# Kernel optimization log

Measured on AMD Instinct MI355X. Metric: run time of the kernel, lower is better.

## Reference

```python
import jax, jax.numpy as jnp
from jax import lax

D_MODEL = 1024
BATCH = 2
SEQ = 8192
DEPTH = 1
DEC_BATCH = 32
DEC_SEQ = 16

CHUNK = 64
N_META = 16
NORM_EPS = 1e-6
RW_HEADS = 16
RW_HEAD_DIM = 64
RW_WIDTH = RW_HEADS * RW_HEAD_DIM
RW_DECAY_RANK = 64
RW_A_RANK = 64
RW_SHIFT_WIDTH = 3 * RW_WIDTH + RW_DECAY_RANK + RW_A_RANK
RW_GN_EPS = 64e-5
GD_HEADS = 8
GD_HEAD_DIM = 128
GD_WIDTH = GD_HEADS * GD_HEAD_DIM
GD_CONV = 4
GD_CONV_WIDTH = 3 * GD_WIDTH
N_BRANCH = 2
OFF_RW_SHIFT = 0
OFF_RW_GATE = OFF_RW_SHIFT + RW_SHIFT_WIDTH
OFF_GD_CONV = OFF_RW_GATE + RW_WIDTH
OFF_GD_BETA = OFF_GD_CONV + GD_CONV_WIDTH
OFF_GD_ALPHA = OFF_GD_BETA + GD_HEADS
OFF_GD_GATE = OFF_GD_ALPHA + GD_HEADS
OFF_MERGE = OFF_GD_GATE + GD_WIDTH
PROJ_WIDTH = OFF_MERGE + N_BRANCH * D_MODEL


def rmsnorm(x, gain, eps=NORM_EPS):
    xf = x.astype(jnp.float32)
    y = xf * lax.rsqrt(jnp.mean(xf * xf, axis=-1, keepdims=True) + eps)
    return (y * gain.astype(jnp.float32)).astype(x.dtype)


def l2norm(x, eps=1e-6):
    return x * lax.rsqrt(jnp.sum(x * x, axis=-1, keepdims=True) + eps)


def _heads(t, n_heads):
    return t.reshape(t.shape[:-1] + (n_heads, -1))


def rwkv7_branch(xs, gate, S0, p):
    B, T, _ = xs.shape
    f32 = jnp.float32
    xs = xs.astype(f32)
    r, k, v, wl, al = jnp.split(xs, [RW_WIDTH, 2 * RW_WIDTH, 3 * RW_WIDTH, 3 * RW_WIDTH + RW_DECAY_RANK], axis=-1)
    w_log = -jax.nn.softplus(-(p['rw_w0'] + jnp.tanh(wl) @ p['rw_w2'])) - 0.5
    decay = jnp.exp(-jnp.exp(w_log))
    a = jax.nn.sigmoid(p['rw_a0'] + al @ p['rw_a2'])
    kk = l2norm(_heads(k * p['rw_k_k'], RW_HEADS))
    k = k * (1.0 + (a - 1.0) * p['rw_k_a'])
    r, k, v, decay, a = (_heads(t, RW_HEADS) for t in (r, k, v, decay, a))

    def step(S, inp):
        r_t, w_t, k_t, v_t, a_t, b_t = inp
        sa = jnp.einsum('bhvk,bhk->bhv', S, a_t)
        S = S * w_t[:, :, None, :] + sa[..., None] * b_t[:, :, None, :] + v_t[..., None] * k_t[:, :, None, :]
        return S, jnp.einsum('bhvk,bhk->bhv', S, r_t)

    time_major = lambda t: jnp.moveaxis(t, 1, 0)
    S, y = lax.scan(step, S0.astype(f32), tuple(time_major(t) for t in (r, decay, k, v, -kk, kk * a)))
    y = jnp.moveaxis(y, 0, 1)
    mean = jnp.mean(y, axis=-1, keepdims=True)
    var = jnp.mean(jnp.square(y - mean), axis=-1, keepdims=True)
    y = ((y - mean) * lax.rsqrt(var + RW_GN_EPS)).reshape(B, T, RW_WIDTH) * p['rw_ln_w'] + p['rw_ln_b']
    bonus = jnp.sum(r * k * p['rw_r_k'], axis=-1, keepdims=True) * v
    y = (y + bonus.reshape(B, T, RW_WIDTH)) * jax.nn.silu(gate.astype(f32))
    return y, S


def gdn_chunk(S, inp):
    q, k, v, g, beta = inp
    L = q.shape[1]
    q, k, v = (jnp.swapaxes(t, 1, 2) for t in (q, k, v))
    g, beta = jnp.swapaxes(g, 1, 2), jnp.swapaxes(beta, 1, 2)
    G = jnp.cumsum(g, axis=-1)
    idx = jnp.arange(L)
    incl = idx[:, None] >= idx[None, :]
    strict = idx[:, None] > idx[None, :]
    decay = jnp.exp(jnp.where(incl, G[..., :, None] - G[..., None, :], -jnp.inf))
    kk = jnp.einsum('bhik,bhjk->bhij', k, k)
    A = jnp.eye(L, dtype=jnp.float32) + jnp.where(strict, beta[..., :, None] * decay * kk, 0.0)
    rhs = jnp.concatenate([(beta * jnp.exp(G))[..., None] * k, beta[..., None] * v], axis=-1)
    sol = lax.linalg.triangular_solve(A, rhs, left_side=True, lower=True, unit_diagonal=True)
    W, U = sol[..., :GD_HEAD_DIM], sol[..., GD_HEAD_DIM:]
    delta = U - jnp.einsum('bhik,bhkv->bhiv', W, S)
    qk = jnp.einsum('bhik,bhjk->bhij', q, k) * decay
    o = jnp.exp(G)[..., None] * jnp.einsum('bhik,bhkv->bhiv', q, S) + jnp.einsum('bhij,bhjv->bhiv', qk, delta)
    G_last = G[..., -1:]
    S_new = jnp.exp(G_last)[..., None] * S + jnp.einsum('bhjk,bhjv->bhkv', k * jnp.exp(G_last - G)[..., None], delta)
    return S_new, jnp.swapaxes(o, 1, 2)


def gdn_sequence(S, q, k, v, g, beta, n_lead):
    B = q.shape[0]
    outs = []
    if n_lead:
        S, o = gdn_chunk(S, tuple(t[:, :n_lead] for t in (q, k, v, g, beta)))
        outs.append(o)
    rest = [t[:, n_lead:] for t in (q, k, v, g, beta)]
    T = rest[0].shape[1]
    L = min(CHUNK, T)
    n = T // L
    to_blocks = lambda t: jnp.moveaxis(t.reshape((B, n, L) + t.shape[2:]), 1, 0)
    S, o = lax.scan(gdn_chunk, S, tuple(to_blocks(t) for t in rest))
    outs.append(jnp.moveaxis(o, 0, 1).reshape((B, T) + o.shape[3:]))
    return jnp.concatenate(outs, axis=1), S


def gdn_branch(conv_in, conv_prev, beta_logit, alpha_logit, gate, S0, n_lead, p):
    B, T, _ = conv_in.shape
    f32 = jnp.float32
    xp = jnp.concatenate([conv_prev.astype(conv_in.dtype), conv_in], axis=1)
    w = p['gd_conv_w']
    conv = sum(w[i] * xp[:, i:i + T] for i in range(GD_CONV))
    conv_new = xp[:, T:]
    act = jax.nn.silu(conv.astype(f32))
    q, k, v = (_heads(t, GD_HEADS) for t in jnp.split(act, 3, axis=-1))
    q = l2norm(q) * GD_HEAD_DIM ** -0.5
    k = l2norm(k)
    beta = jax.nn.sigmoid(beta_logit.astype(f32))
    g = -jnp.exp(p['gd_a_log'].astype(f32)) * jax.nn.softplus(alpha_logit.astype(f32) + p['gd_dt_bias'])
    o, S = gdn_sequence(S0.astype(f32), q, k, v, g, beta, n_lead)
    o = rmsnorm(o, p['gd_norm_w']).reshape(B, T, GD_WIDTH) * jax.nn.silu(gate.astype(f32))
    return o, conv_new, S


def trunk_layer(h, n_lead, shift_prev, conv_prev, s_rw, s_gd, p):
    B, T, _ = h.shape
    xn = rmsnorm(h, p['norm_pre'])
    proj = xn @ p['w_in']
    ps = proj[..., OFF_RW_SHIFT:OFF_RW_GATE]
    prev = jnp.concatenate([shift_prev[:, None, :].astype(ps.dtype), ps[:, :-1]], axis=1)
    xs = ps + p['rw_mu'] * (prev - ps)
    y_rw, s_rw_new = rwkv7_branch(xs, proj[..., OFF_RW_GATE:OFF_GD_CONV], s_rw, p)
    y_gd, conv_new, s_gd_new = gdn_branch(proj[..., OFF_GD_CONV:OFF_GD_BETA], conv_prev,
                                          proj[..., OFF_GD_BETA:OFF_GD_ALPHA], proj[..., OFF_GD_ALPHA:OFF_GD_GATE],
                                          proj[..., OFF_GD_GATE:OFF_MERGE], s_gd, n_lead, p)
    gates = jax.nn.sigmoid(proj[..., OFF_MERGE:].astype(jnp.float32)).reshape(B, T, N_BRANCH, D_MODEL)
    merged = gates[..., 0, :] * (y_rw @ p['w_out_a']) + gates[..., 1, :] * (y_gd @ p['w_out_b'])
    out = (merged @ p['w_out']).astype(h.dtype)
    h = h + rmsnorm(out, p['norm_post'])
    dt = h.dtype
    return h, (ps[:, -1].astype(dt), s_rw_new.astype(dt), conv_new.astype(dt), s_gd_new.astype(dt))


def setup_inputs(seed: int = 0) -> dict:
    key = jax.random.key(seed)
    ks = iter(jax.random.split(key, 32))
    nrm = lambda shape, s: jax.random.normal(next(ks), shape, jnp.float32) * s
    unif = lambda shape, lo, hi: jax.random.uniform(next(ks), shape, jnp.float32, lo, hi)
    Ly = (DEPTH,)
    return {
        'x_prompt': nrm((BATCH, SEQ, D_MODEL), 1.0),
        'x_sample': nrm((DEC_BATCH, DEC_SEQ, D_MODEL), 1.0),
        'state_rwkv_shift': nrm(Ly + (DEC_BATCH, RW_SHIFT_WIDTH), 1.0),
        'state_rwkv_wkv': nrm(Ly + (DEC_BATCH, RW_HEADS, RW_HEAD_DIM, RW_HEAD_DIM), 0.3),
        'state_gdn_conv': nrm(Ly + (DEC_BATCH, GD_CONV - 1, GD_CONV_WIDTH), 1.0),
        'state_gdn_ssm': nrm(Ly + (DEC_BATCH, GD_HEADS, GD_HEAD_DIM, GD_HEAD_DIM), 0.1),
        'meta_tokens': nrm((N_META, D_MODEL), 1.0),
        'norm_pre': 1.0 + nrm(Ly + (D_MODEL,), 0.05),
        'w_in': nrm(Ly + (D_MODEL, PROJ_WIDTH), D_MODEL ** -0.5),
        'rw_mu': unif(Ly + (RW_SHIFT_WIDTH,), 0.0, 1.0),
        'rw_w0': nrm(Ly + (RW_WIDTH,), 0.5),
        'rw_w2': nrm(Ly + (RW_DECAY_RANK, RW_WIDTH), RW_DECAY_RANK ** -0.5),
        'rw_a0': nrm(Ly + (RW_WIDTH,), 0.5),
        'rw_a2': nrm(Ly + (RW_A_RANK, RW_WIDTH), RW_A_RANK ** -0.5),
        'rw_k_k': 0.85 + nrm(Ly + (RW_WIDTH,), 0.05),
        'rw_k_a': 1.0 + nrm(Ly + (RW_WIDTH,), 0.05),
        'rw_r_k': nrm(Ly + (RW_HEADS, RW_HEAD_DIM), 0.1),
        'rw_ln_w': 1.0 + nrm(Ly + (RW_WIDTH,), 0.05),
        'rw_ln_b': nrm(Ly + (RW_WIDTH,), 0.02),
        'gd_conv_w': nrm(Ly + (GD_CONV, GD_CONV_WIDTH), GD_CONV ** -0.5),
        'gd_a_log': jnp.log(unif(Ly + (GD_HEADS,), 1.0, 8.0)),
        'gd_dt_bias': nrm(Ly + (GD_HEADS,), 0.5) - 2.0,
        'gd_norm_w': 1.0 + nrm(Ly + (GD_HEAD_DIM,), 0.05),
        'w_out_a': nrm(Ly + (RW_WIDTH, D_MODEL), RW_WIDTH ** -0.5),
        'w_out_b': nrm(Ly + (GD_WIDTH, D_MODEL), GD_WIDTH ** -0.5),
        'w_out': nrm(Ly + (D_MODEL, D_MODEL), D_MODEL ** -0.5),
        'norm_post': 1.0 + nrm(Ly + (D_MODEL,), 0.05),
    }


def reference(x_prompt, x_sample, state_rwkv_shift, state_rwkv_wkv, state_gdn_conv, state_gdn_ssm,
              meta_tokens, norm_pre, w_in, rw_mu, rw_w0, rw_w2, rw_a0, rw_a2, rw_k_k, rw_k_a, rw_r_k,
              rw_ln_w, rw_ln_b, gd_conv_w, gd_a_log, gd_dt_bias, gd_norm_w, w_out_a, w_out_b, w_out, norm_post):
    Bp = x_prompt.shape[0]
    dtp = x_prompt.dtype
    meta = jnp.broadcast_to(meta_tokens.astype(dtp)[None], (Bp, N_META, D_MODEL))
    hp = jnp.concatenate([meta, x_prompt], axis=1)
    hs = x_sample
# ... rest of the reference not shown
```

## Files before the change

kernel.hip:

```cpp
#include <hip/hip_runtime.h>
#include <hip/hip_cooperative_groups.h>
#include <stdint.h>
#include <stdio.h>
namespace cg = cooperative_groups;

typedef unsigned short bf16_t;
typedef _Float16 f16;
using bf16x8 = __attribute__((ext_vector_type(8))) short;
using f32x4 = __attribute__((ext_vector_type(4))) float;
using u32x4 = __attribute__((ext_vector_type(4))) unsigned int;
using f16x2 = __attribute__((ext_vector_type(2))) _Float16;
using f16x4 = __attribute__((ext_vector_type(4))) _Float16;
using f16x8 = __attribute__((ext_vector_type(8))) _Float16;

#define DM 1024
#define PW 10384
#define VW 10496
#define PJW 6400
#define GTW 4096
#define NSEG 16
#define TS 512
#define M0 1568
#define MP0 1664
#define M1 1024
#define SLOT_ROWS 3712
#define GT_ROWS 4736
#define NSCAN 256
#define C_GDC 3200
#define C_BETA 6272
#define C_ALPHA 6280
#define G_RW 0
#define G_GD 1024
#define G_MA 2048
#define G_MB 3072
#define RWS_ROWB 16384
#define GDS_HB 784
#define GDS_ROWB 6272

struct Params {
  const float *x_prompt, *x_sample, *st_shift, *st_wkv, *st_conv, *st_ssm, *meta, *norm_pre, *w_in, *rw_mu, *rw_w0,
      *rw_w2, *rw_a0, *rw_a2, *rw_k_k, *rw_k_a, *rw_r_k, *rw_ln_w, *rw_ln_b, *gd_conv_w, *gd_a_log, *gd_dt_bias,
      *gd_norm_w, *w_out_a, *w_out_b, *w_out, *norm_post;
  float* out;
  char* ws;
};
#define p (PV(pp))
#define GLOBAL_AS __attribute__((address_space(1)))
#define CONST_AS __attribute__((address_space(4)))
struct ParamsG {
  const GLOBAL_AS float *x_prompt, *x_sample, *st_shift, *st_wkv, *st_conv, *st_ssm, *meta, *norm_pre, *w_in, *rw_mu, *rw_w0,
      *rw_w2, *rw_a0, *rw_a2, *rw_k_k, *rw_k_a, *rw_r_k, *rw_ln_w, *rw_ln_b, *gd_conv_w, *gd_a_log, *gd_dt_bias,
      *gd_norm_w, *w_out_a, *w_out_b, *w_out, *norm_post;
  GLOBAL_AS float* out;
  GLOBAL_AS char* ws;
};
typedef const CONST_AS ParamsG* PP;
__device__ __forceinline__ Params PV(PP pp) {
  Params v;
  v.x_prompt = (const float*)pp->x_prompt;
  v.x_sample = (const float*)pp->x_sample;
  v.st_shift = (const float*)pp->st_shift;
  v.st_wkv = (const float*)pp->st_wkv;
  v.st_conv = (const float*)pp->st_conv;
  v.st_ssm = (const float*)pp->st_ssm;
  v.meta = (const float*)pp->meta;
  v.norm_pre = (const float*)pp->norm_pre;
  v.w_in = (const float*)pp->w_in;
  v.rw_mu = (const float*)pp->rw_mu;
  v.rw_w0 = (const float*)pp->rw_w0;
  v.rw_w2 = (const float*)pp->rw_w2;
  v.rw_a0 = (const float*)pp->rw_a0;
  v.rw_a2 = (const float*)pp->rw_a2;
  v.rw_k_k = (const float*)pp->rw_k_k;
  v.rw_k_a = (const float*)pp->rw_k_a;
  v.rw_r_k = (const float*)pp->rw_r_k;
  v.rw_ln_w = (const float*)pp->rw_ln_w;
  v.rw_ln_b = (const float*)pp->rw_ln_b;
  v.gd_conv_w = (const float*)pp->gd_conv_w;
  v.gd_a_log = (const float*)pp->gd_a_log;
  v.gd_dt_bias = (const float*)pp->gd_dt_bias;
  v.gd_norm_w = (const float*)pp->gd_norm_w;
  v.w_out_a = (const float*)pp->w_out_a;
  v.w_out_b = (const float*)pp->w_out_b;
  v.w_out = (const float*)pp->w_out;
  v.norm_post = (const float*)pp->norm_post;
  v.out = (float*)pp->out;
  v.ws = (char*)pp->ws;
  return v;
}
constexpr size_t al256(size_t x) { return (x + 255) & ~(size_t)255; }
constexpr size_t OO_y_prompt = 0;
constexpr size_t OO_y_sample = OO_y_prompt + (size_t)2 * 8192 * 1024;
constexpr size_t OO_p_shift = OO_y_sample + (size_t)32 * 16 * 1024;
// ... 202 lines not shown
      int kt = r & 15, nt = r >> 4;
      const float* src = w == 0 ? p.w_out_a : (w == 1 ? p.w_out_b : p.w_out);
      bf16_t* dst = w == 0 ? ((bf16_t*)(p.ws + OW_WtA)) : (w == 1 ? ((bf16_t*)(p.ws + OW_WtB)) : ((bf16_t*)(p.ws + OW_WtO)));
      transpose_tile(src, DM, false, dst, kt * 64, nt * 64, tile);
    }
  }
}

__device__ __forceinline__ void xn_item(PP pp, int seg, int item) {
  LAUNDER_PP;
  int wave = tid_l() >> 6, lane = tid_l() & 63;
  int M = seg_M(seg);
  int r = item * 4 + wave;
  bf16_t* o = ((bf16_t*)(p.ws + OW_XN)) + (size_t)r * DM;
  if (r >= M) {
#pragma unroll
    for (int i = 0; i < 4; i++) *(uint2*)(o + (lane + 64 * i) * 4) = make_uint2(0u, 0u);
    return;
  }
  const float4* src = (const float4*)row_src(pp, seg, r);
  float4 v[4];
  float ss = 0.f;
#pragma unroll
  for (int i = 0; i < 4; i++) {
    v[i] = src[lane + 64 * i];
    ss += v[i].x * v[i].x + v[i].y * v[i].y + v[i].z * v[i].z + v[i].w * v[i].w;
  }
  ss = wavesum(ss);
  float rstd = rsqrtf(ss * (1.0f / DM) + 1e-6f);
#pragma unroll
  for (int i = 0; i < 4; i++) {
    float4 g = ((const float4*)p.norm_pre)[lane + 64 * i];
    *(uint2*)(o + (lane + 64 * i) * 4) =
        make_uint2(pack2(v[i].x * rstd * g.x, v[i].y * rstd * g.y), pack2(v[i].z * rstd * g.z, v[i].w * rstd * g.w));
  }
}

__device__ __forceinline__ void norm_item(PP pp, int seg, int item) {
  LAUNDER_PP;
  int wave = tid_l() >> 6, lane = tid_l() & 63;
  int r = item * 4 + wave;
  float* dst = row_dst(pp, seg, r);
  if (!dst) return;
  const float4* h = (const float4*)row_src(pp, seg, r);
  const float4* o = (const float4*)(((float*)(p.ws + OW_OUTB)) + ((size_t)(seg & 1) * MP0 + r) * DM);
  float4 v[4];
  float ss = 0.f;
#pragma unroll
  for (int i = 0; i < 4; i++) {
    v[i] = o[lane + 64 * i];
    ss += v[i].x * v[i].x + v[i].y * v[i].y + v[i].z * v[i].z + v[i].w * v[i].w;
  }
  ss = wavesum(ss);
  float rstd = rsqrtf(ss * (1.0f / DM) + 1e-6f);
#pragma unroll
  for (int i = 0; i < 4; i++) {
    float4 g = ((const float4*)p.norm_post)[lane + 64 * i];
    float4 hh = h[lane + 64 * i];
    ((float4*)dst)[lane + 64 * i] =
        make_float4(hh.x + v[i].x * rstd * g.x, hh.y + v[i].y * rstd * g.y, hh.z + v[i].z * rstd * g.z, hh.w + v[i].w * rstd * g.w);
  }
}

__device__ __forceinline__ void merge_item(PP pp, int item) {
  LAUNDER_PP;
  const int tid = tid_l();
  const int wave = tid >> 6, lane = tid & 63;
  const int r = item * 4 + wave;
  const float4* t1 = (const float4*)((const float*)(p.ws + OW_TMP) + (size_t)r * DM);
  const float4* t2 = (const float4*)((const float*)(p.ws + OW_TMP) + ((size_t)MP0 + r) * DM);
  bf16_t* o = (bf16_t*)(p.ws + OW_MG) + (size_t)r * DM;
#pragma unroll
  for (int i = 0; i < 4; i++) {
    float4 a = t1[lane + 64 * i], b = t2[lane + 64 * i];
    *(uint2*)(o + (lane + 64 * i) * 4) = make_uint2(pack2(a.x + b.x, a.y + b.y), pack2(a.z + b.z, a.w + b.w));
  }
}

#define LDT 32
template <int MODE>
__device__ __forceinline__ void gemm_tile(PP pp, int seg, int tm, int tn, char* smem) {
  LAUNDER_PP;
  const int tid = tid_l(), lane = tid & 63, wid = tid >> 6;
  const int wr = wid >> 1, wc = wid & 1, fr = lane & 15, fq = lane >> 4;
  const int lrow = tid >> 2, lkc = tid & 3;
  const int m0 = tm * 128, n0 = tn * 128;
  bf16_t* GTs = ((bf16_t*)(p.ws + OW_GT)) + (size_t)gt_row0(seg) * GTW;
  f32x4 acc[4][4];
#pragma unroll
  for (int a = 0; a < 4; a++)
#pragma unroll
    for (int b = 0; b < 4; b++) acc[a][b] = (f32x4){0.f, 0.f, 0.f, 0.f};
  {
    const bf16_t* A = (MODE == 0) ? (const bf16_t*)(p.ws + OW_XN)
                    : (MODE == 1) ? (const bf16_t*)(p.ws + OW_YA) + (size_t)(seg & 1) * MP0 * DM
                    : (MODE == 3) ? (const bf16_t*)(p.ws + OW_YB) + (size_t)(seg & 1) * MP0 * DM
                                  : (const bf16_t*)(p.ws + OW_MG);
    const bf16_t* Bt = (const bf16_t*)(p.ws + (MODE == 0 ? OW_WtIn : (MODE == 1 ? OW_WtA : (MODE == 3 ? OW_WtB : OW_WtO))));
    u32x4 ra[2], rb[2];
    const bf16_t* gA = A + (size_t)(m0 + lrow) * DM + lkc * 8;
    const bf16_t* gB = Bt + (size_t)(n0 + lrow) * DM + lkc * 8;
    const int wofs = lrow * 64 + ((lkc ^ ((lrow >> 2) & 3)) << 4);
    const int rofs = fr * 64 + ((fq ^ ((fr >> 2) & 3)) << 4);
    __syncthreads();
#pragma unroll
    for (int i = 0; i < 2; i++) {
      ra[i] = *(const u32x4*)(gA + (size_t)i * 64 * DM);
      rb[i] = *(const u32x4*)(gB + (size_t)i * 64 * DM);
    }
#pragma unroll
    for (int i = 0; i < 2; i++) {
      *(u32x4*)(smem + wofs + i * 4096) = ra[i];
      *(u32x4*)(smem + 8192 + wofs + i * 4096) = rb[i];
    }
#pragma unroll
    for (int i = 0; i < 2; i++) {
      ra[i] = *(const u32x4*)(gA + (size_t)i * 64 * DM + 32);
      rb[i] = *(const u32x4*)(gB + (size_t)i * 64 * DM + 32);
    }
    lds_barrier();
#pragma unroll 1
    for (int kt = 0; kt < 32; kt++) {
      const char* cA = smem + (kt & 1) * 16384 + wr * 4096 + rofs;
      const char* cB = smem + (kt & 1) * 16384 + 8192 + wc * 4096 + rofs;
      bf16x8 xa[4];
#pragma unroll
      for (int i = 0; i < 4; i++) xa[i] = *(const bf16x8*)(cA + i * 1024);
#pragma unroll
      for (int ni = 0; ni < 4; ni++) {
        const bf16x8 wb = *(const bf16x8*)(cB + ni * 1024);
#pragma unroll
        for (int mi = 0; mi < 4; mi++)
          acc[ni][mi] = __builtin_amdgcn_mfma_f32_16x16x32_bf16(wb, xa[mi], acc[ni][mi], 0, 0, 0);
      }
      if (kt + 1 < 32) {
        char* nx = smem + ((kt + 1) & 1) * 16384;
#pragma unroll
        for (int i = 0; i < 2; i++) {
          *(u32x4*)(nx + wofs + i * 4096) = ra[i];
          *(u32x4*)(nx + 8192 + wofs + i * 4096) = rb[i];
        }
        if (kt + 2 < 32) {
#pragma unroll
          for (int i = 0; i < 2; i++) {
            ra[i] = *(const u32x4*)(gA + (size_t)i * 64 * DM + (kt + 2) * 32);
            rb[i] = *(const u32x4*)(gB + (size_t)i * 64 * DM + (kt + 2) * 32);
          }
        }
      }
      lds_barrier();
    }
  }
  float* OUTBp = (MODE == 2) ? (float*)(p.ws + OW_OUTB) + (size_t)(seg & 1) * MP0 * DM
                             : (float*)(p.ws + OW_TMP) + (size_t)(MODE == 3 ? 1 : 0) * MP0 * DM;
#pragma unroll
  for (int ni = 0; ni < 4; ni++)
#pragma unroll
    for (int mi = 0; mi < 4; mi++) {
      const int m = m0 + wr * 64 + mi * 16 + fr;
      const int n = n0 + wc * 64 + ni * 16 + fq * 4;
      f32x4 c = acc[ni][mi];
      if (MODE == 0) {
        uint2 o = make_uint2(pack2(c[0], c[1]), pack2(c[2], c[3]));
        if (tn < PJW / 128) *(uint2*)(((bf16_t*)(p.ws + OW_PJA)) + (size_t)m * PJW + n) = o;
        else *(uint2*)(GTs + (size_t)m * GTW + (n - PJW)) = o;
      } else if (MODE == 1) {
        uint2 ga = *(const uint2*)(GTs + (size_t)m * GTW + G_MA + n);
        *(float4*)(OUTBp + (size_t)m * DM + n) =
            make_float4(sigmoidf_(bf2f(ga.x & 0xffff)) * c[0], sigmoidf_(bf2f(ga.x >> 16)) * c[1],
                        sigmoidf_(bf2f(ga.y & 0xffff)) * c[2], sigmoidf_(bf2f(ga.y >> 16)) * c[3]);
      } else if (MODE == 3) {
        uint2 gb = *(const uint2*)(GTs + (size_t)m * GTW + G_MB + n);
        *(float4*)(OUTBp + (size_t)m * DM + n) =
            make_float4(sigmoidf_(bf2f(gb.x & 0xffff)) * c[0], sigmoidf_(bf2f(gb.x >> 16)) * c[1],
                        sigmoidf_(bf2f(gb.y & 0xffff)) * c[2], sigmoidf_(bf2f(gb.y >> 16)) * c[3]);
      } else {
        *(float4*)(OUTBp + (size_t)m * DM + n) = make_float4(c[0], c[1], c[2], c[3]);
      }
    }
}

__device__ __forceinline__ void rw_prepass_item(PP pp, int seg, int grp, int slab, char* smem) {
  LAUNDER_PP;
  float* lwa = (float*)smem;
  const int tid = tid_l();
  const int r0 = grp * 8;
  int seq, t0, len;
  row_seq(seg, r0, seq, t0, len);
  const bool prompt = seq < 2;
  const float* prev0 = nullptr;
  if (t0 == 0) {
    if (seg == 0) prev0 = prompt ? nullptr : p.st_shift + (size_t)(seq - 2) * 3200;
    else prev0 = ((float*)(p.ws + OW_CSH)) + ((size_t)(seg & 1) * 2 + seq) * 3200;
  }
  __syncthreads();
  {
    const int j = tid & 127;
    const float mu = p.rw_mu[3072 + j];
#pragma unroll
    for (int i = 0; i < 4; i++) {
      int tok = (tid >> 7) + 2 * i;
      int row = r0 + tok;
      float ps = bf2f(((bf16_t*)(p.ws + OW_PJA))[(size_t)row * PJW + 3072 + j]);
      float pv;
      if (tok == 0 && t0 == 0) pv = prev0 ? prev0[3072 + j] : 0.f;
      else pv = bf2f(((bf16_t*)(p.ws + OW_PJA))[(size_t)(row - 1) * PJW + 3072 + j]);
      float xs = ps + mu * (pv - ps);
      lwa[tok * 128 + j] = j < 64 ? tanhf(xs) : xs;
      if (slab == 0 && t0 + tok == len - 1) {
        if (prompt) {
          ((float*)(p.ws + OW_CSH))[((size_t)((seg + 1) & 1) * 2 + seq) * 3200 + 3072 + j] = ps;
          if (seg == NSEG - 1) (p.out + OO_p_shift)[(size_t)seq * 3200 + 3072 + j] = ps;
        } else {
          (p.out + OO_s_shift)[(size_t)(seq - 2) * 3200 + 3072 + j] = ps;
        }
      }
    }
  }
  __syncthreads();
  const int c = slab * 256 + tid;
  float dw[8], da[8];
  {
    const float w0 = p.rw_w0[c], a0 = p.rw_a0[c];
#pragma unroll
    for (int t = 0; t < 8; t++) { dw[t] = w0; da[t] = a0; }
  }
  for (int j = 0; j < 64; j += 4) {
    float w2v[4], a2v[4];
#pragma unroll
    for (int e = 0; e < 4; e++) {
      w2v[e] = p.rw_w2[(size_t)(j + e) * DM + c];
      a2v[e] = p.rw_a2[(size_t)(j + e) * DM + c];
    }
#pragma unroll
    for (int t = 0; t < 8; t++) {
      float4 lw = *(const float4*)(lwa + t * 128 + j);
      float4 la = *(const float4*)(lwa + t * 128 + 64 + j);
      dw[t] += lw.x * w2v[0] + lw.y * w2v[1] + lw.z * w2v[2] + lw.w * w2v[3];
      da[t] += la.x * a2v[0] + la.y * a2v[1] + la.z * a2v[2] + la.w * a2v[3];
    }
  }
  const float mur = p.rw_mu[c], muk = p.rw_mu[1024 + c], muv = p.rw_mu[2048 + c];
  const float kk_w = p.rw_k_k[c], ka_w = p.rw_k_a[c], rk_w = p.rw_r_k[c];
  float pr, pk, pv;
  if (t0 == 0) {
    pr = prev0 ? prev0[c] : 0.f; pk = prev0 ? prev0[1024 + c] : 0.f; pv = prev0 ? prev0[2048 + c] : 0.f;
  } else {
    const bf16_t* q = ((bf16_t*)(p.ws + OW_PJA)) + (size_t)(r0 - 1) * PJW;
    pr = bf2f(q[c]); pk = bf2f(q[1024 + c]); pv = bf2f(q[2048 + c]);
  }
  const int head = c >> 6, e = c & 63;
  const int srow0 = slot_row0(seg);
  char* rws = ((char*)(p.ws + OW_RWS)) + ((size_t)(srow0 + r0) * 16 + head) * 1024;
  float* rwb = ((float*)(p.ws + OW_RWB)) + (size_t)(srow0 + r0) * 16 + head;
#pragma unroll
  for (int t = 0; t < 8; t++) {
    const int row = r0 + t;
    const bf16_t* q = ((bf16_t*)(p.ws + OW_PJA)) + (size_t)row * PJW;
    float cr = bf2f(q[c]), ck = bf2f(q[1024 + c]), cv = bf2f(q[2048 + c]);
    float xr = cr + mur * (pr - cr), xk = ck + muk * (pk - ck), xv = cv + muv * (pv - cv);
    pr = cr; pk = ck; pv = cv;
    float w_log = -softplusf_(-dw[t]) - 0.5f;
// ... 20 lines not shown
          float* ps = (p.out + OO_p_shift) + (size_t)seq * 3200;
          ps[c] = cr; ps[1024 + c] = ck; ps[2048 + c] = cv;
        }
      } else {
        float* ps = (p.out + OO_s_shift) + (size_t)(seq - 2) * 3200;
        ps[c] = cr; ps[1024 + c] = ck; ps[2048 + c] = cv;
      }
    }
  }
}

__device__ __forceinline__ void gd_prepass_item(PP pp, int seg, int grp, int slab) {
  LAUNDER_PP;
  const int tid = tid_l();
  const int r0 = grp * 16;
  int seq, t0, len;
  row_seq(seg, r0, seq, t0, len);
  const bool prompt = seq < 2;
  const int c = slab * 512 + 2 * tid;
  const int kind = slab >> 1;
  const int head = (c & 1023) >> 7, e = c & 127;
  float2 x0, x1, x2;
  if (t0 == 0) {
    const float* cp = nullptr;
    if (seg == 0) cp = prompt ? nullptr : p.st_conv + (size_t)(seq - 2) * 3 * 3072;
    else cp = ((float*)(p.ws + OW_CCV)) + ((size_t)(seg & 1) * 2 + seq) * 3 * 3072;
    if (cp) {
      x0 = *(const float2*)(cp + c); x1 = *(const float2*)(cp + 3072 + c); x2 = *(const float2*)(cp + 6144 + c);
    } else {
      x0 = x1 = x2 = make_float2(0.f, 0.f);
    }
  } else {
    uint32_t u0 = *(const uint32_t*)(((bf16_t*)(p.ws + OW_PJA)) + (size_t)(r0 - 3) * PJW + C_GDC + c);
    uint32_t u1 = *(const uint32_t*)(((bf16_t*)(p.ws + OW_PJA)) + (size_t)(r0 - 2) * PJW + C_GDC + c);
    uint32_t u2 = *(const uint32_t*)(((bf16_t*)(p.ws + OW_PJA)) + (size_t)(r0 - 1) * PJW + C_GDC + c);
    x0 = make_float2(bf2f(u0 & 0xffff), bf2f(u0 >> 16));
    x1 = make_float2(bf2f(u1 & 0xffff), bf2f(u1 >> 16));
    x2 = make_float2(bf2f(u2 & 0xffff), bf2f(u2 >> 16));
  }
  const float2 w0 = *(const float2*)(p.gd_conv_w + c), w1 = *(const float2*)(p.gd_conv_w + 3072 + c),
               w2 = *(const float2*)(p.gd_conv_w + 6144 + c), w3 = *(const float2*)(p.gd_conv_w + 9216 + c);
  const float a_exp = __expf(p.gd_a_log[head]);
  const float dtb = p.gd_dt_bias[head];
  char* gds = ((char*)(p.ws + OW_GDS)) + ((size_t)(slot_row0(seg) + r0) * 8 + head) * GDS_HB;
#pragma unroll 4
  for (int t = 0; t < 16; t++) {
    const int row = r0 + t;
    uint32_t u = *(const uint32_t*)(((bf16_t*)(p.ws + OW_PJA)) + (size_t)row * PJW + C_GDC + c);
    float2 x3 = make_float2(bf2f(u & 0xffff), bf2f(u >> 16));
    float cx = w0.x * x0.x + w1.x * x1.x + w2.x * x2.x + w3.x * x3.x;
    float cy = w0.y * x0.y + w1.y * x1.y + w2.y * x2.y + w3.y * x3.y;
    x0 = x1; x1 = x2; x2 = x3;
    float ax = siluf_(cx), ay = siluf_(cy);
    float sc = 1.0f;
    if (kind < 2) {
      float ss = wavesum(ax * ax + ay * ay);
      sc = rsqrtf(ss + 1e-6f);
      if (kind == 0) sc *= 0.08838834764831845f;
    }
    if (kind >= 1) {
      float beta = sigmoidf_(bf2f(((bf16_t*)(p.ws + OW_PJA))[(size_t)row * PJW + C_BETA + head]));
      sc *= sqrtf(beta);
    }
    ax *= sc; ay *= sc;
    char* o = gds + (size_t)t * GDS_ROWB;
    f16x2 hv = {(f16)ax, (f16)ay};
    *(f16x2*)(o + kind * 256 + e * 2) = hv;
    if (kind == 0 && (tid & 63) == 0) {
      float g = -a_exp * softplusf_(bf2f(((bf16_t*)(p.ws + OW_PJA))[(size_t)row * PJW + C_ALPHA + head]) + dtb);
      *(float*)(o + 768) = __expf(g);
    }
    int jj = t0 + t - (len - 3);
    if (jj >= 0) {
      if (prompt) {
        *(float2*)(((float*)(p.ws + OW_CCV)) + (((size_t)((seg + 1) & 1) * 2 + seq) * 3 + jj) * 3072 + c) = x3;
        if (seg == NSEG - 1) *(float2*)((p.out + OO_p_conv) + ((size_t)seq * 3 + jj) * 3072 + c) = x3;
      } else {
        *(float2*)((p.out + OO_s_conv) + ((size_t)(seq - 2) * 3 + jj) * 3072 + c) = x3;
      }
    }
  }
}

struct RwOps { f16x4 r, k, a, b; float4 w; float vv; };
__device__ __forceinline__ RwOps rw_ld(const char* Ls, int q, int v) {
  RwOps o;
  o.r = *(const f16x4*)(Ls + q * 8);
  o.k = *(const f16x4*)(Ls + 128 + q * 8);
  o.a = *(const f16x4*)(Ls + 256 + q * 8);
  o.b = *(const f16x4*)(Ls + 384 + q * 8);
  o.w = *(const float4*)(Ls + 512 + q * 16);
  o.vv = *(const float*)(Ls + 768 + v * 4);
  return o;
}
__device__ __forceinline__ float rw_step(const RwOps& o, float4& S) {
  float sa0 = (float)o.a[0] * S.x;
  float sa1 = (float)o.a[2] * S.z;
  sa0 = fmaf((float)o.a[1], S.y, sa0);
  sa1 = fmaf((float)o.a[3], S.w, sa1);
  float t0 = fmaf(o.vv, (float)o.k[0], S.x * o.w.x);
  float t1 = fmaf(o.vv, (float)o.k[1], S.y * o.w.y);
  float t2 = fmaf(o.vv, (float)o.k[2], S.z * o.w.z);
  float t3 = fmaf(o.vv, (float)o.k[3], S.w * o.w.w);
  const float sa = rowsum16(sa0 + sa1);
  S.x = fmaf(sa, (float)o.b[0], t0);
  S.y = fmaf(sa, (float)o.b[1], t1);
  S.z = fmaf(sa, (float)o.b[2], t2);
  S.w = fmaf(sa, (float)o.b[3], t3);
  float y0 = (float)o.r[0] * S.x;
  float y1 = (float)o.r[2] * S.z;
  y0 = fmaf((float)o.r[1], S.y, y0);
  y1 = fmaf((float)o.r[3], S.w, y1);
  return rowsum16(y0 + y1);
}
__device__ __forceinline__ void rw_scan_run(const char* __restrict__ gsrc  , int len, float4& S,
                            float* __restrict__ yo  , int q, int v, char* smem) {
  const int tid = tid_l();
  const int nch = len >> 4;
  const int lstep = tid >> 6, loff = (tid & 63) * 16;
  u32x4 st[4];
#pragma unroll
  for (int i = 0; i < 4; i++) st[i] = *(const u32x4*)(gsrc + (size_t)(lstep + 4 * i) * RWS_ROWB + loff);
  __syncthreads();
#pragma unroll
  for (int i = 0; i < 4; i++) *(u32x4*)(smem + (lstep + 4 * i) * 1024 + loff) = st[i];
  u32x4 st2[4];
#pragma unroll
  for (int i = 0; i < 4; i++) st2[i] = st[i];
  if (nch > 1) {
#pragma unroll
    for (int i = 0; i < 4; i++) st[i] = *(const u32x4*)(gsrc + (size_t)(16 + lstep + 4 * i) * RWS_ROWB + loff);
  }
  if (nch > 2) {
#pragma unroll
    for (int i = 0; i < 4; i++) st2[i] = *(const u32x4*)(gsrc + (size_t)(32 + lstep + 4 * i) * RWS_ROWB + loff);
  }
  __syncthreads();
  for (int c = 0; c < nch; c++) {
    const char* L = smem + (c & 1) * 16384;
    float ykeep = 0.f;
    RwOps oa = rw_ld(L, q, v);
#pragma unroll 1
    for (int t = 0; t < 16; t += 2) {
      const RwOps ob = rw_ld(L + (t + 1) * 1024, q, v);
      asm volatile("" ::: "memory");
      const float ya = rw_step(oa, S);
      ykeep = (q == t) ? ya : ykeep;
      oa = rw_ld(L + ((t + 2) & 15) * 1024, q, v);
      asm volatile("" ::: "memory");
      const float yb = rw_step(ob, S);
      ykeep = (q == t + 1) ? yb : ykeep;
    }
    yo[(size_t)(c * 16 + q) * DM] = ykeep;
    if (c + 1 < nch) {
      char* Ln = smem + ((c + 1) & 1) * 16384;
#pragma unroll
      for (int i = 0; i < 4; i++) *(u32x4*)(Ln + (lstep + 4 * i) * 1024 + loff) = st[i];
#pragma unroll
      for (int i = 0; i < 4; i++) st[i] = st2[i];
      if (c + 3 < nch) {
#pragma unroll
        for (int i = 0; i < 4; i++)
          st2[i] = *(const u32x4*)(gsrc + (size_t)((c + 3) * 16 + lstep + 4 * i) * RWS_ROWB + loff);
      }
    }
    lds_barrier();
  }
}

struct GdOps { f16x8 qv, kv; float vv, eg; };
__device__ __forceinline__ GdOps gd_ld(const char* Ls, int q, int cl) {
  GdOps o;
  o.kv = *(const f16x8*)(Ls + 256 + q * 16);
  o.vv = (float)*(const f16*)(Ls + 512 + cl * 2);
  o.eg = *(const float*)(Ls + 768);
  o.qv = *(const f16x8*)(Ls + q * 16);
  return o;
}
typedef float f32x2 __attribute__((ext_vector_type(2)));
__device__ __forceinline__ float gd_step(const GdOps& o, float (&s)[8]) {
  f32x2 s2[4], k2[4], q2[4];
#pragma unroll
  for (int j = 0; j < 4; j++) {
    s2[j] = (f32x2){s[2 * j], s[2 * j + 1]};
    k2[j] = (f32x2){(float)o.kv[2 * j], (float)o.kv[2 * j + 1]};
  }
  f32x2 acc = k2[0] * s2[0];
  acc = k2[1] * s2[1] + acc;
  acc = k2[2] * s2[2] + acc;
  acc = k2[3] * s2[3] + acc;
  const f32x2 eg2 = (f32x2){o.eg, o.eg};
  f32x2 es[4];
#pragma unroll
  for (int j = 0; j < 4; j++) es[j] = s2[j] * eg2;
  const float ks = rowsum16(acc[0] + acc[1]);
  const float d = fmaf(-o.eg, ks, o.vv);
  const f32x2 d2 = (f32x2){d, d};
#pragma unroll
  for (int j = 0; j < 4; j++) s2[j] = k2[j] * d2 + es[j];
#pragma unroll
  for (int j = 0; j < 4; j++) q2[j] = (f32x2){(float)o.qv[2 * j], (float)o.qv[2 * j + 1]};
  f32x2 oacc = q2[0] * s2[0];
  oacc = q2[1] * s2[1] + oacc;
  oacc = q2[2] * s2[2] + oacc;
  oacc = q2[3] * s2[3] + oacc;
#pragma unroll
  for (int j = 0; j < 4; j++) { s[2 * j] = s2[j][0]; s[2 * j + 1] = s2[j][1]; }
  return rowsum16(oacc[0] + oacc[1]);
}
__device__ __forceinline__ void gd_scan_run(const char* __restrict__ gsrc  , int len, float (&s)[8],
                            float* __restrict__ oo  , int q, int cl, char* smem) {
  const int tid = tid_l();
  const int nch = len >> 4;
  u32x4 st[4];
  int lt[4], lo[4];
#pragma unroll
  for (int i = 0; i < 4; i++) {
    int id = tid + 256 * i;
    if (id > 783) id = 783;
    lt[i] = id / 49;
    lo[i] = (id % 49) * 16;
  }
#pragma unroll
  for (int i = 0; i < 4; i++) st[i] = *(const u32x4*)(gsrc + (size_t)lt[i] * GDS_ROWB + lo[i]);
  __syncthreads();
#pragma unroll
  for (int i = 0; i < 4; i++) *(u32x4*)(smem + lt[i] * GDS_HB + lo[i]) = st[i];
  u32x4 st2[4];
#pragma unroll
  for (int i = 0; i < 4; i++) st2[i] = st[i];
  if (nch > 1) {
#pragma unroll
    for (int i = 0; i < 4; i++) st[i] = *(const u32x4*)(gsrc + (size_t)(16 + lt[i]) * GDS_ROWB + lo[i]);
  }
  if (nch > 2) {
#pragma unroll
    for (int i = 0; i < 4; i++) st2[i] = *(const u32x4*)(gsrc + (size_t)(32 + lt[i]) * GDS_ROWB + lo[i]);
  }
  __syncthreads();
  for (int c = 0; c < nch; c++) {
    const char* L = smem + (c & 1) * 16384;
    float okeep = 0.f;
    GdOps oa = gd_ld(L, q, cl);
#pragma unroll 1
    for (int t = 0; t < 16; t += 2) {
      const GdOps ob = gd_ld(L + (t + 1) * GDS_HB, q, cl);
      asm volatile("" ::: "memory");
      const float ya = gd_step(oa, s);
      okeep = (q == t) ? ya : okeep;
      oa = gd_ld(L + ((t + 2) & 15) * GDS_HB, q, cl);
      asm volatile("" ::: "memory");
      const float yb = gd_step(ob, s);
      okeep = (q == t + 1) ? yb : okeep;
    }
    oo[(size_t)(c * 16 + q) * DM] = okeep;
    if (c + 1 < nch) {
      char* Ln = smem + ((c + 1) & 1) * 16384;
#pragma unroll
      for (int i = 0; i < 4; i++) *(u32x4*)(Ln + lt[i] * GDS_HB + lo[i]) = st[i];
#pragma unroll
      for (int i = 0; i < 4; i++) st[i] = st2[i];
      if (c + 3 < nch) {
#pragma unroll
        for (int i = 0; i < 4; i++) st2[i] = *(const u32x4*)(gsrc + (size_t)((c + 3) * 16 + lt[i]) * GDS_ROWB + lo[i]);
      }
    }
    lds_barrier();
  }
}

__device__ __forceinline__ void sample_scan_task(PP pp, int task, char* smem) {
  LAUNDER_PP;
  const int sj = task >> 7, j = task & 127, kind = j >> 6, jj = j & 63;
  const int tid = tid_l(), q = tid & 15;
  const int row0 = 1056 + sj * 16;
  if (kind == 0) {
    const int head = jj >> 2, v = (jj & 3) * 16 + (tid >> 4);
    const float* sin = p.st_wkv + ((size_t)sj * 16 + head) * 4096;
    float* sout = (p.out + OO_s_wkv) + ((size_t)sj * 16 + head) * 4096;
    float4 S = *(const float4*)(sin + v * 64 + 4 * q);
    rw_scan_run(((char*)(p.ws + OW_RWS)) + ((size_t)row0 * 16 + head) * 1024, 16, S, ((float*)(p.ws + OW_YRW)) + (size_t)row0 * DM + head * 64 + v, q, v, smem);
    *(float4*)(sout + v * 64 + 4 * q) = S;
  } else {
    const int head = jj >> 3, cl = (jj & 7) * 16 + (tid >> 4);
    const float* sin = p.st_ssm + ((size_t)sj * 8 + head) * 16384;
    float* sout = (p.out + OO_s_ssm) + ((size_t)sj * 8 + head) * 16384;
    float s[8];
#pragma unroll
    for (int i = 0; i < 8; i++) s[i] = sin[(size_t)(8 * q + i) * 128 + cl];
    gd_scan_run(((char*)(p.ws + OW_GDS)) + ((size_t)row0 * 8 + head) * GDS_HB, 16, s, ((float*)(p.ws + OW_OGD)) + (size_t)row0 * DM + head * 128 + cl, q, cl, smem);
#pragma unroll
// ... 207 lines not shown
```

Measured before the change: 2.774 ms.

## Switch GEMM tiles to 32x32x16 MFMA and fuse f16 converts via fma_mix in scans

The GEMM tile now issues 32x32x16 bf16 MFMA instructions into four 16-float accumulators per wave instead of sixteen 16x16x32 MFMAs. This cuts the number of LDS fragment loads and MFMA issues per k-step, and the epilogue indexing is rewritten to match the new accumulator layout. Separately, the RWKV and GDN recurrent scan steps use inline-asm v_fma_mix_f32 so the f16 operands feed FMAs directly without separate conversion instructions. The inline asm can limit compiler scheduling, and the GDN step drops the packed f32x2 arithmetic it used before.

```diff
diff --git a/kernel.hip b/kernel.hip
--- a/kernel.hip
+++ b/kernel.hip
@@ -9,6 +9,7 @@
 using bf16x8 = __attribute__((ext_vector_type(8))) short;
 using f32x4 = __attribute__((ext_vector_type(4))) float;
 using u32x4 = __attribute__((ext_vector_type(4))) unsigned int;
+using f32x16 = __attribute__((ext_vector_type(16))) float;
 using f16x2 = __attribute__((ext_vector_type(2))) _Float16;
 using f16x4 = __attribute__((ext_vector_type(4))) _Float16;
 using f16x8 = __attribute__((ext_vector_type(8))) _Float16;
@@ -377,15 +378,17 @@
 __device__ __forceinline__ void gemm_tile(PP pp, int seg, int tm, int tn, char* smem) {
   LAUNDER_PP;
   const int tid = tid_l(), lane = tid & 63, wid = tid >> 6;
-  const int wr = wid >> 1, wc = wid & 1, fr = lane & 15, fq = lane >> 4;
+  const int wr = wid >> 1, wc = wid & 1, l31 = lane & 31, lh = lane >> 5;
   const int lrow = tid >> 2, lkc = tid & 3;
   const int m0 = tm * 128, n0 = tn * 128;
   bf16_t* GTs = ((bf16_t*)(p.ws + OW_GT)) + (size_t)gt_row0(seg) * GTW;
-  f32x4 acc[4][4];
-#pragma unroll
-  for (int a = 0; a < 4; a++)
-#pragma unroll
-    for (int b = 0; b < 4; b++) acc[a][b] = (f32x4){0.f, 0.f, 0.f, 0.f};
+  f32x16 acc[2][2];
+#pragma unroll
+  for (int a = 0; a < 2; a++)
+#pragma unroll
+    for (int b = 0; b < 2; b++)
+#pragma unroll
+      for (int e = 0; e < 16; e++) acc[a][b][e] = 0.f;
   {
     const bf16_t* A = (MODE == 0) ? (const bf16_t*)(p.ws + OW_XN)
                     : (MODE == 1) ? (const bf16_t*)(p.ws + OW_YA) + (size_t)(seg & 1) * MP0 * DM
@@ -396,7 +399,9 @@
     const bf16_t* gA = A + (size_t)(m0 + lrow) * DM + lkc * 8;
     const bf16_t* gB = Bt + (size_t)(n0 + lrow) * DM + lkc * 8;
     const int wofs = lrow * 64 + ((lkc ^ ((lrow >> 2) & 3)) << 4);
-    const int rofs = fr * 64 + ((fq ^ ((fr >> 2) & 3)) << 4);
+    const int sw = (l31 >> 2) & 3;
+    const int rofs0 = l31 * 64 + (((0 + lh) ^ sw) << 4);
+    const int rofs1 = l31 * 64 + (((2 + lh) ^ sw) << 4);
     __syncthreads();
 #pragma unroll
     for (int i = 0; i < 2; i++) {
@@ -416,17 +421,17 @@
     lds_barrier();
 #pragma unroll 1
     for (int kt = 0; kt < 32; kt++) {
-      const char* cA = smem + (kt & 1) * 16384 + wr * 4096 + rofs;
-      const char* cB = smem + (kt & 1) * 16384 + 8192 + wc * 4096 + rofs;
-      bf16x8 xa[4];
-#pragma unroll
-      for (int i = 0; i < 4; i++) xa[i] = *(const bf16x8*)(cA + i * 1024);
-#pragma unroll
-      for (int ni = 0; ni < 4; ni++) {
-        const bf16x8 wb = *(const bf16x8*)(cB + ni * 1024);
-#pragma unroll
-        for (int mi = 0; mi < 4; mi++)
-          acc[ni][mi] = __builtin_amdgcn_mfma_f32_16x16x32_bf16(wb, xa[mi], acc[ni][mi], 0, 0, 0);
+      const char* cA = smem + (kt & 1) * 16384 + wr * 4096;
+      const char* cB = smem + (kt & 1) * 16384 + 8192 + wc * 4096;
+#pragma unroll
+      for (int ks = 0; ks < 2; ks++) {
+        const int ro = ks ? rofs1 : rofs0;
+        const bf16x8 x0 = *(const bf16x8*)(cA + ro), x1 = *(const bf16x8*)(cA + 2048 + ro);
+        const bf16x8 w0 = *(const bf16x8*)(cB + ro), w1 = *(const bf16x8*)(cB + 2048 + ro);
+        acc[0][0] = __builtin_amdgcn_mfma_f32_32x32x16_bf16(w0, x0, acc[0][0], 0, 0, 0);
+        acc[0][1] = __builtin_amdgcn_mfma_f32_32x32x16_bf16(w0, x1, acc[0][1], 0, 0, 0);
+        acc[1][0] = __builtin_amdgcn_mfma_f32_32x32x16_bf16(w1, x0, acc[1][0], 0, 0, 0);
+        acc[1][1] = __builtin_amdgcn_mfma_f32_32x32x16_bf16(w1, x1, acc[1][1], 0, 0, 0);
       }
       if (kt + 1 < 32) {
         char* nx = smem + ((kt + 1) & 1) * 16384;
@@ -449,30 +454,27 @@
   float* OUTBp = (MODE == 2) ? (float*)(p.ws + OW_OUTB) + (size_t)(seg & 1) * MP0 * DM
                              : (float*)(p.ws + OW_TMP) + (size_t)(MODE == 3 ? 1 : 0) * MP0 * DM;
 #pragma unroll
-  for (int ni = 0; ni < 4; ni++)
-#pragma unroll
-    for (int mi = 0; mi < 4; mi++) {
-      const int m = m0 + wr * 64 + mi * 16 + fr;
-      const int n = n0 + wc * 64 + ni * 16 + fq * 4;
-      f32x4 c = acc[ni][mi];
-      if (MODE == 0) {
-        uint2 o = make_uint2(pack2(c[0], c[1]), pack2(c[2], c[3]));
-        if (tn < PJW / 128) *(uint2*)(((bf16_t*)(p.ws + OW_PJA)) + (size_t)m * PJW + n) = o;
-        else *(uint2*)(GTs + (size_t)m * GTW + (n - PJW)) = o;
-      } else if (MODE == 1) {
-        uint2 ga = *(const uint2*)(GTs + (size_t)m * GTW + G_MA + n);
-        *(float4*)(OUTBp + (size_t)m * DM + n) =
-            make_float4(sigmoidf_(bf2f(ga.x & 0xffff)) * c[0], sigmoidf_(bf2f(ga.x >> 16)) * c[1],
-                        sigmoidf_(bf2f(ga.y & 0xffff)) * c[2], sigmoidf_(bf2f(ga.y >> 16)) * c[3]);
-      } else if (MODE == 3) {
-        uint2 gb = *(const uint2*)(GTs + (size_t)m * GTW + G_MB + n);
-        *(float4*)(OUTBp + (size_t)m * DM + n) =
-            make_float4(sigmoidf_(bf2f(gb.x & 0xffff)) * c[0], sigmoidf_(bf2f(gb.x >> 16)) * c[1],
-                        sigmoidf_(bf2f(gb.y & 0xffff)) * c[2], sigmoidf_(bf2f(gb.y >> 16)) * c[3]);
-      } else {
-        *(float4*)(OUTBp + (size_t)m * DM + n) = make_float4(c[0], c[1], c[2], c[3]);
-      }
-    }
+  for (int ni = 0; ni < 2; ni++)
+#pragma unroll
+    for (int mi = 0; mi < 2; mi++)
+#pragma unroll
+      for (int g = 0; g < 4; g++) {
+        const int m = m0 + wr * 64 + mi * 32 + l31;
+        const int n = n0 + wc * 64 + ni * 32 + 8 * g + 4 * lh;
+        const float c0 = acc[ni][mi][4 * g], c1 = acc[ni][mi][4 * g + 1], c2 = acc[ni][mi][4 * g + 2], c3 = acc[ni][mi][4 * g + 3];
+        if (MODE == 0) {
+          uint2 o = make_uint2(pack2(c0, c1), pack2(c2, c3));
+          if (tn < PJW / 128) *(uint2*)(((bf16_t*)(p.ws + OW_PJA)) + (size_t)m * PJW + n) = o;
+          else *(uint2*)(GTs + (size_t)m * GTW + (n - PJW)) = o;
+        } else if (MODE == 1 || MODE == 3) {
+          uint2 ga = *(const uint2*)(GTs + (size_t)m * GTW + (MODE == 1 ? G_MA : G_MB) + n);
+          *(float4*)(OUTBp + (size_t)m * DM + n) =
+              make_float4(sigmoidf_(bf2f(ga.x & 0xffff)) * c0, sigmoidf_(bf2f(ga.x >> 16)) * c1,
+                          sigmoidf_(bf2f(ga.y & 0xffff)) * c2, sigmoidf_(bf2f(ga.y >> 16)) * c3);
+        } else {
+          *(float4*)(OUTBp + (size_t)m * DM + n) = make_float4(c0, c1, c2, c3);
+        }
+      }
 }
 
 __device__ __forceinline__ void rw_prepass_item(PP pp, int seg, int grp, int slab, char* smem) {
@@ -659,6 +661,23 @@
   }
 }
 
+
+using u32x2 = __attribute__((ext_vector_type(2))) unsigned int;
+__device__ __forceinline__ float fmix_lo(unsigned h, float b, float c) {
+  float d;
+  asm("v_fma_mix_f32 %0, %1, %2, %3 op_sel_hi:[1,0,0]" : "=v"(d) : "v"(h), "v"(b), "v"(c));
+  return d;
+}
+__device__ __forceinline__ float fmix_hi(unsigned h, float b, float c) {
+  float d;
+  asm("v_fma_mix_f32 %0, %1, %2, %3 op_sel:[1,0,0] op_sel_hi:[1,0,0]" : "=v"(d) : "v"(h), "v"(b), "v"(c));
+  return d;
+}
+__device__ __forceinline__ float vmul1(float a, float b) {
+  float d;
+  asm("v_mul_f32 %0, %1, %2" : "=v"(d) : "v"(a), "v"(b));
+  return d;
+}
 struct RwOps { f16x4 r, k, a, b; float4 w; float vv; };
 __device__ __forceinline__ RwOps rw_ld(const char* Ls, int q, int v) {
   RwOps o;
@@ -671,23 +690,27 @@
   return o;
 }
 __device__ __forceinline__ float rw_step(const RwOps& o, float4& S) {
-  float sa0 = (float)o.a[0] * S.x;
-  float sa1 = (float)o.a[2] * S.z;
-  sa0 = fmaf((float)o.a[1], S.y, sa0);
-  sa1 = fmaf((float)o.a[3], S.w, sa1);
-  float t0 = fmaf(o.vv, (float)o.k[0], S.x * o.w.x);
-  float t1 = fmaf(o.vv, (float)o.k[1], S.y * o.w.y);
-  float t2 = fmaf(o.vv, (float)o.k[2], S.z * o.w.z);
-  float t3 = fmaf(o.vv, (float)o.k[3], S.w * o.w.w);
+  const u32x2 rw = __builtin_bit_cast(u32x2, o.r), kw = __builtin_bit_cast(u32x2, o.k),
+              aw = __builtin_bit_cast(u32x2, o.a), bw = __builtin_bit_cast(u32x2, o.b);
+  const float z = 0.f;
+  float sa0 = fmix_lo(aw[0], S.x, z);
+  float sa1 = fmix_lo(aw[1], S.z, z);
+  sa0 = fmix_hi(aw[0], S.y, sa0);
+  sa1 = fmix_hi(aw[1], S.w, sa1);
+  float t0 = vmul1(S.x, o.w.x), t1 = vmul1(S.y, o.w.y), t2 = vmul1(S.z, o.w.z), t3 = vmul1(S.w, o.w.w);
+  t0 = fmix_lo(kw[0], o.vv, t0);
+  t1 = fmix_hi(kw[0], o.vv, t1);
+  t2 = fmix_lo(kw[1], o.vv, t2);
+  t3 = fmix_hi(kw[1], o.vv, t3);
   const float sa = rowsum16(sa0 + sa1);
-  S.x = fmaf(sa, (float)o.b[0], t0);
-  S.y = fmaf(sa, (float)o.b[1], t1);
-  S.z = fmaf(sa, (float)o.b[2], t2);
-  S.w = fmaf(sa, (float)o.b[3], t3);
-  float y0 = (float)o.r[0] * S.x;
-  float y1 = (float)o.r[2] * S.z;
-  y0 = fmaf((float)o.r[1], S.y, y0);
-  y1 = fmaf((float)o.r[3], S.w, y1);
+  S.x = fmix_lo(bw[0], sa, t0);
+  S.y = fmix_hi(bw[0], sa, t1);
+  S.z = fmix_lo(bw[1], sa, t2);
+  S.w = fmix_hi(bw[1], sa, t3);
+  float y0 = fmix_lo(rw[0], S.x, z);
+  float y1 = fmix_lo(rw[1], S.z, z);
+  y0 = fmix_hi(rw[0], S.y, y0);
+  y1 = fmix_hi(rw[1], S.w, y1);
   return rowsum16(y0 + y1);
 }
 __device__ __forceinline__ void rw_scan_run(const char* __restrict__ gsrc  , int len, float4& S,
@@ -754,36 +777,35 @@
   o.qv = *(const f16x8*)(Ls + q * 16);
   return o;
 }
-typedef float f32x2 __attribute__((ext_vector_type(2)));
 __device__ __forceinline__ float gd_step(const GdOps& o, float (&s)[8]) {
-  f32x2 s2[4], k2[4], q2[4];
-#pragma unroll
-  for (int j = 0; j < 4; j++) {
-    s2[j] = (f32x2){s[2 * j], s[2 * j + 1]};
-    k2[j] = (f32x2){(float)o.kv[2 * j], (float)o.kv[2 * j + 1]};
-  }
-  f32x2 acc = k2[0] * s2[0];
-  acc = k2[1] * s2[1] + acc;
-  acc = k2[2] * s2[2] + acc;
-  acc = k2[3] * s2[3] + acc;
-  const f32x2 eg2 = (f32x2){o.eg, o.eg};
-  f32x2 es[4];
-#pragma unroll
-  for (int j = 0; j < 4; j++) es[j] = s2[j] * eg2;
-  const float ks = rowsum16(acc[0] + acc[1]);
+  const u32x4 kw = __builtin_bit_cast(u32x4, o.kv), qw = __builtin_bit_cast(u32x4, o.qv);
+  const float z = 0.f;
+  float a0 = fmix_lo(kw[0], s[0], z);
+  float a1 = fmix_lo(kw[2], s[4], z);
+  a0 = fmix_hi(kw[0], s[1], a0);
+  a1 = fmix_hi(kw[2], s[5], a1);
+  a0 = fmix_lo(kw[1], s[2], a0);
+  a1 = fmix_lo(kw[3], s[6], a1);
+  a0 = fmix_hi(kw[1], s[3], a0);
+  a1 = fmix_hi(kw[3], s[7], a1);
+  float es[8];
+#pragma unroll
+  for (int i = 0; i < 8; i++) es[i] = vmul1(o.eg, s[i]);
+  const float ks = rowsum16(a0 + a1);
   const float d = fmaf(-o.eg, ks, o.vv);
-  const f32x2 d2 = (f32x2){d, d};
-#pragma unroll
-  for (int j = 0; j < 4; j++) s2[j] = k2[j] * d2 + es[j];
-#pragma unroll
-  for (int j = 0; j < 4; j++) q2[j] = (f32x2){(float)o.qv[2 * j], (float)o.qv[2 * j + 1]};
-  f32x2 oacc = q2[0] * s2[0];
-  oacc = q2[1] * s2[1] + oacc;
-  oacc = q2[2] * s2[2] + oacc;
-  oacc = q2[3] * s2[3] + oacc;
-#pragma unroll
-  for (int j = 0; j < 4; j++) { s[2 * j] = s2[j][0]; s[2 * j + 1] = s2[j][1]; }
-  return rowsum16(oacc[0] + oacc[1]);
+  s[0] = fmix_lo(kw[0], d, es[0]); s[1] = fmix_hi(kw[0], d, es[1]);
+  s[2] = fmix_lo(kw[1], d, es[2]); s[3] = fmix_hi(kw[1], d, es[3]);
+  s[4] = fmix_lo(kw[2], d, es[4]); s[5] = fmix_hi(kw[2], d, es[5]);
+  s[6] = fmix_lo(kw[3], d, es[6]); s[7] = fmix_hi(kw[3], d, es[7]);
+  float o0 = fmix_lo(qw[0], s[0], z);
+  float o1 = fmix_lo(qw[2], s[4], z);
+  o0 = fmix_hi(qw[0], s[1], o0);
+  o1 = fmix_hi(qw[2], s[5], o1);
+  o0 = fmix_lo(qw[1], s[2], o0);
+  o1 = fmix_lo(qw[3], s[6], o1);
+  o0 = fmix_hi(qw[1], s[3], o0);
+  o1 = fmix_hi(qw[3], s[7], o1);
+  return rowsum16(o0 + o1);
 }
 __device__ __forceinline__ void gd_scan_run(const char* __restrict__ gsrc  , int len, float (&s)[8],
                             float* __restrict__ oo  , int q, int cl, char* smem) {
```

Measured after the change: 2.735 ms. About the same (-1.4%).
